# Kernel tuning notes

Hardware: AMD Instinct MI355X
Metric: run time of the kernel (lower is better)

The kernel has to match this reference:

```python
import math
import jax, jax.numpy as jnp
from jax import lax

D_MODEL = 1024
BATCH = 16
SEQ = 4096
DEPTH = 2

N_META = 16
BLOCK = 128
PAD_LEN = BLOCK - N_META
EPS = 1e-6
NEG_INF = -1e30

N_BRANCH = 4
D_BRANCH = 256

FOX_HEADS = 4
FOX_DH = 64

MLA_HEADS = 4
MLA_NOPE = 64
MLA_ROPE = 32
MLA_DV = 64
MLA_Q_RANK = 192
MLA_KV_RANK = 128
ROPE_BASE = 10000.0

GDN_HEADS = 4
GDN_DK = 64
GDN_DV = 64
GDN_CONV = 4
GDN_CHUNK = 64

LRU_WIDTH = 256
LRU_BLOCKS = 4
LRU_CONV = 4
LRU_C = 8.0

D_FF = 2816

OFF_FOX_QKV = 0
OFF_FOX_F = OFF_FOX_QKV + 3 * FOX_HEADS * FOX_DH
OFF_MLA_CQ = OFF_FOX_F + FOX_HEADS
OFF_MLA_CKV = OFF_MLA_CQ + MLA_Q_RANK
OFF_MLA_KR = OFF_MLA_CKV + MLA_KV_RANK
OFF_GDN_QKV = OFF_MLA_KR + MLA_ROPE
OFF_GDN_A = OFF_GDN_QKV + GDN_HEADS * (2 * GDN_DK + GDN_DV)
OFF_GDN_B = OFF_GDN_A + GDN_HEADS
OFF_GDN_G = OFF_GDN_B + GDN_HEADS
OFF_LRU = OFF_GDN_G + GDN_HEADS * GDN_DV
N_IN = OFF_LRU + LRU_WIDTH


def rmsnorm(x, g):
    xf = x.astype(jnp.float32)
    y = xf * lax.rsqrt(jnp.mean(xf * xf, axis=-1, keepdims=True) + EPS)
    return y.astype(x.dtype) * g


def l2norm(x):
    return x * lax.rsqrt(jnp.sum(x * x, axis=-1, keepdims=True) + EPS)


def swiglu(h, wi, wo):
    gu = h @ wi
    g, u = jnp.split(gu, 2, axis=-1)
    return (jax.nn.silu(g) * u) @ wo


def causal_dwconv(x, w):
    K, C = w.shape
    return lax.conv_general_dilated(
        x, w[:, None, :].astype(x.dtype), window_strides=(1,), padding=[(K - 1, 0)],
        dimension_numbers=('NWC', 'WIO', 'NWC'), feature_group_count=C)


def rope(x, cos, sin):
    half = x.shape[-1] // 2
    x1, x2 = x[..., :half], x[..., half:]
    return jnp.concatenate([x1 * cos - x2 * sin, x2 * cos + x1 * sin], axis=-1)


def blocked_causal_attention(q, k, v, scale, cum=None):
    B, H, T, dk = q.shape
    nb = T // BLOCK
    kpos = jnp.arange(T)
    key_ok = kpos >= PAD_LEN
    q_blocks = jnp.moveaxis(q.reshape(B, H, nb, BLOCK, dk), 2, 0)
    xs = (jnp.arange(nb), q_blocks)
    if cum is not None:
        xs = xs + (jnp.moveaxis(cum.reshape(B, H, nb, BLOCK), 2, 0),)

    def one_block(blk):
        i, q_i = blk[0], blk[1]
        s = jnp.einsum('bhqd,bhkd->bhqk', q_i, k, preferred_element_type=jnp.float32) * scale
        if cum is not None:
            s = s + blk[2][..., :, None] - cum[:, :, None, :]
        qpos = i * BLOCK + jnp.arange(BLOCK)
        mask = (kpos[None, :] <= qpos[:, None]) & key_ok[None, :]
        s = jnp.where(mask, s, NEG_INF)
        prob = jax.nn.softmax(s, axis=-1)
        return jnp.einsum('bhqk,bhkd->bhqd', prob.astype(v.dtype), v)

    out = lax.map(one_block, xs)
    return jnp.moveaxis(out, 0, 2).reshape(B, H, T, v.shape[-1])


def fox_branch(p, b_f):
    B, T, _ = p.shape
    qkv = p[..., OFF_FOX_QKV:OFF_FOX_F].reshape(B, T, 3, FOX_HEADS, FOX_DH)
    q = qkv[:, :, 0].transpose(0, 2, 1, 3)
    k = qkv[:, :, 1].transpose(0, 2, 1, 3)
    v = qkv[:, :, 2].transpose(0, 2, 1, 3)
    log_f = jax.nn.log_sigmoid((p[..., OFF_FOX_F:OFF_MLA_CQ] + b_f).astype(jnp.float32))
    cum = jnp.cumsum(log_f, axis=1).transpose(0, 2, 1)
    o = blocked_causal_attention(q, k, v, FOX_DH ** -0.5, cum)
    return o.transpose(0, 2, 1, 3).reshape(B, T, FOX_HEADS * FOX_DH)


def mla_branch(p, g_qn, w_q_up, g_kvn, w_kv_up, cos, sin):
    B, T, _ = p.shape
    cq = rmsnorm(p[..., OFF_MLA_CQ:OFF_MLA_CKV], g_qn)
    q = (cq @ w_q_up).reshape(B, T, MLA_HEADS, MLA_NOPE + MLA_ROPE)
    ckv = rmsnorm(p[..., OFF_MLA_CKV:OFF_MLA_KR], g_kvn)
    kv = (ckv @ w_kv_up).reshape(B, T, MLA_HEADS, MLA_NOPE + MLA_DV)
    k_rope = rope(p[..., OFF_MLA_KR:OFF_GDN_QKV], cos, sin)
    q_rope = rope(q[..., MLA_NOPE:], cos[:, None], sin[:, None])
    q = jnp.concatenate([q[..., :MLA_NOPE], q_rope], axis=-1)
    k = jnp.concatenate([kv[..., :MLA_NOPE],
                         jnp.broadcast_to(k_rope[:, :, None], (B, T, MLA_HEADS, MLA_ROPE))], axis=-1)
    v = kv[..., MLA_NOPE:]
    o = blocked_causal_attention(q.transpose(0, 2, 1, 3), k.transpose(0, 2, 1, 3),
                                 v.transpose(0, 2, 1, 3), (MLA_NOPE + MLA_ROPE) ** -0.5)
    return o.transpose(0, 2, 1, 3).reshape(B, T, MLA_HEADS * MLA_DV)


def gdn_branch(p, conv_w, a_log, dt_bias, g_on):
    B, T, _ = p.shape
    H, DK, DV, C = GDN_HEADS, GDN_DK, GDN_DV, GDN_CHUNK
    f32 = jnp.float32
    qkv = jax.nn.silu(causal_dwconv(p[..., OFF_GDN_QKV:OFF_GDN_A], conv_w)).astype(f32)
    q = l2norm(qkv[..., :H * DK].reshape(B, T, H, DK)) * DK ** -0.5
    k = l2norm(qkv[..., H * DK:2 * H * DK].reshape(B, T, H, DK))
    v = qkv[..., 2 * H * DK:].reshape(B, T, H, DV)
    beta = jax.nn.sigmoid(p[..., OFF_GDN_B:OFF_GDN_G].astype(f32))
    g = -jnp.exp(a_log.astype(f32)) * jax.nn.softplus(
        p[..., OFF_GDN_A:OFF_GDN_B].astype(f32) + dt_bias.astype(f32))
    nc = T // C

    def chunks(t):
        return jnp.moveaxis(t, 2, 1).reshape((B, H, nc, C) + t.shape[3:])

    q, k, v, beta, g = chunks(q), chunks(k), chunks(v), chunks(beta), chunks(g)
    G = jnp.cumsum(g, axis=-1)
    idx = jnp.arange(C)
    strict = idx[:, None] > idx[None, :]
    incl = idx[:, None] >= idx[None, :]
    decay = jnp.exp(jnp.where(incl, G[..., :, None] - G[..., None, :], NEG_INF))
    kb = k * beta[..., None]
    vb = v * beta[..., None]
    m = jnp.eye(C, dtype=f32) + jnp.where(
        strict, jnp.einsum('bhnik,bhnjk->bhnij', kb, k) * decay, 0.0)
    rhs = jnp.concatenate([kb * jnp.exp(G)[..., None], vb], axis=-1)
    sol = lax.linalg.triangular_solve(m, rhs, left_side=True, lower=True, unit_diagonal=True)
    w, u = sol[..., :DK], sol[..., DK:]
    qk = jnp.where(incl, jnp.einsum('bhnik,bhnjk->bhnij', q, k) * decay, 0.0)
    q_dec = q * jnp.exp(G)[..., None]
    k_dec = k * jnp.exp(G[..., -1:] - G)[..., None]
    g_last = jnp.exp(G[..., -1])
    xs = (jnp.moveaxis(q_dec, 2, 0), jnp.moveaxis(k_dec, 2, 0), jnp.moveaxis(w, 2, 0),
          jnp.moveaxis(u, 2, 0), jnp.moveaxis(qk, 2, 0), jnp.moveaxis(g_last, 2, 0))

    def step(S, inp):
        q_c, k_c, w_c, u_c, qk_c, gl_c = inp
        v_new = u_c - jnp.einsum('bhck,bhkv->bhcv', w_c, S)
        o_c = jnp.einsum('bhck,bhkv->bhcv', q_c, S) + jnp.einsum('bhij,bhjv->bhiv', qk_c, v_new)
        S = S * gl_c[..., None, None] + jnp.einsum('bhck,bhcv->bhkv', k_c, v_new)
        return S, o_c

    S0 = jnp.zeros((B, H, DK, DV), f32)
    _, o = lax.scan(step, S0, xs)
    o = jnp.moveaxis(o, 0, 2).reshape(B, H, T, DV).transpose(0, 2, 1, 3)
    gate = jax.nn.silu(p[..., OFF_GDN_G:OFF_LRU].astype(f32)).reshape(B, T, H, DV)
    o = rmsnorm(o, g_on) * gate
    return o.reshape(B, T, H * DV).astype(p.dtype)


def rglru_branch(p, valid, conv_w, conv_b, w_a, b_a, w_x, b_x, lam):
    B, T, _ = p.shape
    f32 = jnp.float32
    xr = causal_dwconv(p[..., OFF_LRU:N_IN], conv_w) + conv_b
    xr = jnp.where(valid[None, :, None], xr, 0)
    xb = xr.reshape(B, T, LRU_BLOCKS, LRU_WIDTH // LRU_BLOCKS)
    r = jax.nn.sigmoid(jnp.einsum('btni,nij->btnj', xb, w_a).reshape(B, T, LRU_WIDTH) + b_a).astype(f32)
    ig = jax.nn.sigmoid(jnp.einsum('btni,nij->btnj', xb, w_x).reshape(B, T, LRU_WIDTH) + b_x).astype(f32)
    log_a = -LRU_C * r * jax.nn.softplus(-lam.astype(f32))
    a = jnp.exp(log_a)
    b = jnp.sqrt(-jnp.expm1(2.0 * log_a)) * ig * xr.astype(f32)

    def combine(e1, e2):
        return (e1[0] * e2[0], e2[0] * e1[1] + e2[1])

    _, h = lax.associative_scan(combine, (a, b), axis=1)
    return h.astype(p.dtype)


def hybrid_mixer(u, valid, cos, sin, w_in, fox_bf, mla_gq, mla_wq, mla_gkv, mla_wkv,
                 gdn_conv, gdn_alog, gdn_dtb, gdn_gon, lru_conv, lru_conv_b, lru_wa, lru_ba,
                 lru_wx, lru_bx, lru_lam, w_gate, b_gate, w_branch, w_out):
    p = u @ w_in
    ys = (fox_branch(p, fox_bf),
          mla_branch(p, mla_gq, mla_wq, mla_gkv, mla_wkv, cos, sin),
          gdn_branch(p, gdn_conv, gdn_alog, gdn_dtb, gdn_gon),
          rglru_branch(p, valid, lru_conv, lru_conv_b, lru_wa, lru_ba, lru_wx, lru_bx, lru_lam))
    merged = jax.nn.sigmoid(u @ w_gate[0] + b_gate[0]) * (ys[0] @ w_branch[0])
    for n in range(1, N_BRANCH):
        merged = merged + jax.nn.sigmoid(u @ w_gate[n] + b_gate[n]) * (ys[n] @ w_branch[n])
    return merged @ w_out


def setup_inputs(seed: int = 0) -> dict:
    key = jax.random.key(seed)
    k = jax.random.split(key, 32)
    f32 = jnp.float32
    D, L, F = D_MODEL, DEPTH, D_FF

    def nrm(i, shape, scale):
        return scale * jax.random.normal(k[i], shape, f32)

    def gain(i, shape):
        return 1.0 + 0.02 * jax.random.normal(k[i], shape, f32)

    u_a = jax.random.uniform(k[22], (L, LRU_WIDTH), f32, 0.9, 0.999)
    a_base = u_a ** (1.0 / LRU_C)
    lru_lam = jnp.log(a_base) - jnp.log1p(-a_base)
    dt = jnp.exp(jax.random.uniform(k[14], (L, GDN_HEADS), f32, math.log(1e-3), math.log(1e-1)))
    gdn_dtb = dt + jnp.log(-jnp.expm1(-dt))
    gdn_alog = jnp.log(jax.random.uniform(k[13], (L, GDN_HEADS), f32, 1.0, 16.0))
    return {
        "x": nrm(0, (BATCH, SEQ, D), 1.0),
        "meta": nrm(1, (N_META, D), 1.0),
        "ln_ffn1": gain(2, (L, D)),
        "ffn1_wi": nrm(3, (L, D, 2 * F), D ** -0.5),
        "ffn1_wo": nrm(4, (L, F, D), F ** -0.5),
        "ln_mix": gain(5, (L, D)),
        "w_in": nrm(6, (L, D, N_IN), D ** -0.5),
        "fox_bf": 3.0 + nrm(7, (L, FOX_HEADS), 0.1),
        "mla_gq": gain(8, (L, MLA_Q_RANK)),
        "mla_wq": nrm(9, (L, MLA_Q_RANK, MLA_HEADS * (MLA_NOPE + MLA_ROPE)), MLA_Q_RANK ** -0.5),
        "mla_gkv": gain(10, (L, MLA_KV_RANK)),
        "mla_wkv": nrm(11, (L, MLA_KV_RANK, MLA_HEADS * (MLA_NOPE + MLA_DV)), MLA_KV_RANK ** -0.5),
# ... rest of the reference not shown
```

## Files before the change

### kernel.hip

```cpp
#include <hip/hip_runtime.h>
#include <hip/hip_cooperative_groups.h>
#include <cstdio>
#include <cstring>
namespace cg = cooperative_groups;

#ifndef SUBREP
#define SUBREP 0
#endif
#ifndef REP_MASK
#define REP_MASK 0
#endif
#ifndef GK_MASK
#define GK_MASK 0xff
#endif
#ifndef EN_MASK
#define EN_MASK 0xff
#endif
#ifndef ONE_LAUNCH
#define ONE_LAUNCH 1
#endif

#define LAS __attribute__((address_space(3)))
typedef unsigned short bf16_t;
typedef short bf16x8 __attribute__((ext_vector_type(8)));
typedef float f32x4 __attribute__((ext_vector_type(4)));
typedef float f32x16 __attribute__((ext_vector_type(16)));
typedef unsigned u32x4 __attribute__((ext_vector_type(4)));
typedef unsigned u32x2 __attribute__((ext_vector_type(2)));

constexpr int NB = 16, TT = 4224, NT = NB * TT, DM = 1024, FF = 2816, PADL = 112, PN = 2560;
constexpr int HR = NT / 2;
constexpr float EPS = 1e-6f, LOG2E = 1.4426950408889634f;
constexpr int NTHR = 512, LDS_BYTES = 131072;
constexpr int PC_FQ = 0, PC_FK = 256, PC_FV = 512, PC_CQ = 768, PC_CKV = 960, PC_KR = 1088, PC_GQ = 1120, PC_GK = 1376, PC_GV = 1632,
              PC_GG = 1888, PC_LRU = 2144, PC_FF = 2400, PC_GA = 2404, PC_GB = 2408;
constexpr size_t W_WI1 = 0, W_WO1 = W_WI1 + 5632ull * 1024 * 2, W_WI2 = W_WO1 + 1024ull * 2816 * 2, W_WO2 = W_WI2 + 5632ull * 1024 * 2,
                 W_WIN = W_WO2 + 1024ull * 2816 * 2, W_WUP = W_WIN + 2560ull * 1024 * 2, W_WG = W_WUP + 1024ull * 384 * 2,
                 W_WB = W_WG + 4096ull * 1024 * 2, W_WOUT = W_WB + 4096ull * 256 * 2, W_LAYER = W_WOUT + 1024ull * 1024 * 2;
constexpr size_t OFF_H = 0, OFF_W = OFF_H + (size_t)NT * DM * 4, OFF_UN = OFF_W + 2 * W_LAYER, OFF_BIG = OFF_UN + (size_t)NT * DM * 2,
                 OFF_REST = OFF_BIG + (size_t)NT * FF * 2;
constexpr size_t OFF_AMLA = OFF_REST, OFF_QM = OFF_AMLA + (size_t)NT * 384 * 2, OFF_KM = OFF_QM + (size_t)NT * 384 * 2,
                 OFF_CUM = OFF_KM + (size_t)NT * 384 * 2, OFF_ROPE = OFF_CUM + (size_t)NB * 4 * TT * 4, OFF_SS = OFF_ROPE + (size_t)TT * 32 * 4, WS_END = OFF_SS + (size_t)NT * 6 * 8;
constexpr size_t OFF_MERGED = OFF_REST;
constexpr size_t OFF_VTF = OFF_BIG + (size_t)NT * PN * 2;
static_assert(OFF_VTF + (size_t)NT * 256 * 2 <= OFF_REST, "vtf");
static_assert(WS_END <= (1ull << 30), "workspace");
constexpr size_t OO_YS = 0, OO_VM = OO_YS + (size_t)NT * 1024 * 2, OO_GW = OO_VM + (size_t)NT * 256 * 2,
                 OO_GU = OO_GW + (size_t)NB * 4 * 66 * 4096 * 2, OO_END = OO_GU + (size_t)NB * 4 * 66 * 4096 * 2;
static_assert(OO_END <= (size_t)NB * 4096 * 1024 * 4, "out scratch");

struct KP { const float* in[31]; char* ws; char* out; int lo, hi;
    __device__ __forceinline__ const float* inp(int i) const { return in[i]; } };
typedef KP KPA;

__device__ __forceinline__ unsigned cvt_pk_bf16(float lo, float hi) { unsigned r; asm("v_cvt_pk_bf16_f32 %0, %1, %2" : "=v"(r) : "v"(lo), "v"(hi)); return r; }
__device__ __forceinline__ bf16_t f2bf(float f) { return (bf16_t)(cvt_pk_bf16(f, 0.f) & 0xffffu); }
__device__ __forceinline__ float bf2f(bf16_t b) { return __uint_as_float(((unsigned)b) << 16); }
__device__ __forceinline__ float bflo(unsigned w) { return __uint_as_float(w << 16); }
__device__ __forceinline__ float bfhi(unsigned w) { return __uint_as_float(w & 0xffff0000u); }
__device__ __forceinline__ float sigmoidf_(float x) { return __builtin_amdgcn_rcpf(1.0f + __expf(-x)); }
__device__ __forceinline__ float siluf_(float x) { return x * sigmoidf_(x); }
__device__ __forceinline__ int otid() { int t = threadIdx.x; asm volatile("" : "+v"(t)); return t; }
__device__ __forceinline__ int obid() { return (int)blockIdx.x; }
__device__ __forceinline__ int ogdim() { return (int)gridDim.x; }
__device__ __forceinline__ float wave_sum(float v) {
#pragma unroll
    for (int o = 32; o >= 1; o >>= 1) v += __shfl_xor(v, o);
    return v;
}

namespace pg8 {
constexpr int BM = 256, BK = 64, HALF = 128, HTB = HALF * BK * 2, NXCD = 8, WGM = 8;
__device__ __forceinline__ int lds_byte(int r, int c) { const int st = (r >> 4) * 2 + (c >> 5), rr = r & 15, cc = c & 31, ob = rr * 64 + cc * 2; return st * 1024 + (ob ^ (((ob >> 9) & 1) << 5)); }
__device__ __forceinline__ void stage_rc(int b, int& R, int& C) { const int st = b / 1024, sb = b % 1024, swz = sb ^ (((sb >> 9) & 1) << 5); R = (st >> 1) * 16 + swz / 64; C = (st & 1) * 32 + (swz % 64) / 2; }
__device__ __forceinline__ int perm32(int rho) { const int n = rho >> 4, i = rho & 15; return 8 * (i >> 2) + 4 * n + (i & 3); }

__device__ __forceinline__ const char* uptr(const char* p) { const unsigned long long v = (unsigned long long)p;
    const unsigned lo = __builtin_amdgcn_readfirstlane((unsigned)v), hi = __builtin_amdgcn_readfirstlane((unsigned)(v >> 32)); return (const char*)(((unsigned long long)hi << 32) | lo); }
struct Unit { int pm, pn; const char* pa; const char* pb; };
struct Sched {
    int nM, nN, nwg, G, c, mode; const char* A; const char* B; size_t tA, tB;
    __device__ void init(int nM_, int nN_, int G_, int c_, int mode_, const void* A_, int lda, const void* B_, int ldb) {
        nM = nM_; nN = nN_; nwg = nM * nN; G = G_; c = c_; mode = mode_; A = (const char*)A_; B = (const char*)B_; tA = (size_t)BM * lda * 2; tB = (size_t)BM * ldb * 2; }
    __device__ bool next(int i, Unit& u) const {
        const long L = (long)i * G + c; if (L >= nwg) return false;
        int wgid = (int)L; { const int q = nwg / NXCD, r = nwg % NXCD, xcd = wgid % NXCD, off = wgid / NXCD; wgid = (xcd < r ? xcd * (q + 1) : r * (q + 1) + (xcd - r) * q) + off; }
        const int nig = WGM * nN, gid = wgid / nig, fm = gid * WGM, gsz = (nM - fm) < WGM ? (nM - fm) : WGM;
        u.pm = fm + ((wgid % nig) % gsz); u.pn = (wgid % nig) / gsz;
        if (mode == 0) { u.pa = A + (size_t)u.pm * tA; u.pb = B + (size_t)u.pn * tB; }
        else { const int g = u.pn >> 2, q = u.pn & 3; u.pa = A + (size_t)u.pm * tA + (size_t)g * 512; u.pb = B + (size_t)g * (1024ull * 256 * 2) + (size_t)q * tB; }
        return true;
    }
};

template <class Epi>
// ... 373 lines not shown
            for (int hh = 0; hh < 4; ++hh) { kr[hh * 96 + 64 + lane] = o1; kr[hh * 96 + 80 + lane] = o2; }
        }
    }
}
__device__ __forceinline__ void fox_cum_item(const KP& p, int l, LAS unsigned char* lds, int bh) {
    const int tid = otid(), wid = tid >> 6, lane = tid & 63;
    const int b = bh >> 2, h = bh & 3;
    const bf16_t* P = (const bf16_t*)(p.ws + OFF_BIG) + (size_t)b * TT * PN + PC_FF + h; float* cum = (float*)(p.ws + OFF_CUM) + (size_t)bh * TT;
    const float bf = p.inp(7)[l * 4 + h];
    LAS float* wtot = (LAS float*)lds;
    float v[9]; float run = 0.f;
#pragma unroll
    for (int e = 0; e < 9; ++e) { const int t = tid * 9 + e; float x = 0.f;
        if (t >= PADL && t < TT) { const float z = bf2f(P[(size_t)t * PN]) + bf; x = fminf(z, 0.f) - log1pf(expf(-fabsf(z))); }
        run += x; v[e] = run; }
    float inc = run;
#pragma unroll
    for (int o = 1; o < 64; o <<= 1) { const float u = __shfl_up(inc, o); if (lane >= o) inc += u; }
    __syncthreads();
    if (lane == 63) wtot[wid] = inc;
    __syncthreads();
    float off = inc - run;
#pragma unroll
    for (int w = 0; w < 8; ++w) if (w < wid) off += wtot[w];
#pragma unroll
    for (int e = 0; e < 9; ++e) { const int t = tid * 9 + e; if (t < TT) cum[t] = (off + v[e]) * LOG2E; }
    __syncthreads();
}

constexpr int GS = 72;
template <bool SWAP>
__device__ __forceinline__ f32x4 mma_nt(const LAS bf16_t* A, const LAS bf16_t* B, int ti, int tj, int lane, f32x4 acc) {
    const int fr = lane & 15, fq = lane >> 4;
#pragma unroll
    for (int ks = 0; ks < 2; ++ks) {
        const bf16x8 a = *(const LAS bf16x8*)(A + (ti * 16 + fr) * GS + ks * 32 + fq * 8);
        const bf16x8 b = *(const LAS bf16x8*)(B + (tj * 16 + fr) * GS + ks * 32 + fq * 8);
        acc = SWAP ? __builtin_amdgcn_mfma_f32_16x16x32_bf16(b, a, acc, 0, 0, 0) : __builtin_amdgcn_mfma_f32_16x16x32_bf16(a, b, acc, 0, 0, 0);
    }
    return acc;
}

__device__ __forceinline__ void lru_item(const KP& p, int l, LAS unsigned char* lds, int item) {
    const int tid = otid(), wid = tid >> 6, lane = tid & 63, j = tid & 63, tq = tid >> 6, fr = lane & 15, fq = lane >> 4;
    const int b = item >> 2, n = item & 3, c = n * 64 + j;
    const bf16_t* P = (const bf16_t*)(p.ws + OFF_BIG) + (size_t)b * TT * PN + PC_LRU + c;
    bf16_t* YS = (bf16_t*)(p.out + OO_YS) + (size_t)b * TT * 1024 + 768 + n * 64;
    LAS float* xs = (LAS float*)lds;
    LAS float* as = xs + 4096;
    LAS float* bs = as + 4096;
    LAS bf16_t* Xb = (LAS bf16_t*)(bs + 4096);
    LAS bf16_t* WaT = Xb + 64 * GS;
    LAS bf16_t* WxT = WaT + 64 * GS;
    const float* cw = p.inp(16) + (size_t)l * 4 * 256;
    const float w0 = cw[c], w1 = cw[256 + c], w2 = cw[512 + c], w3 = cw[768 + c], cb = p.inp(17)[l * 256 + c];
    __syncthreads();
    { const float* WA = p.inp(18) + ((size_t)(l * 4 + n)) * 4096; const float* WX = p.inp(20) + ((size_t)(l * 4 + n)) * 4096;
      for (int e = tid; e < 4096; e += NTHR) { const int i = e >> 6, jj = e & 63; WaT[jj * GS + i] = f2bf(WA[e]); WxT[jj * GS + i] = f2bf(WX[e]); } }
    for (int e = tid; e < 64 * 64; e += NTHR) YS[(size_t)(e >> 6) * 1024 + (e & 63)] = 0;
    float gba[2], gbx[2], gc[2];
#pragma unroll
    for (int q = 0; q < 2; ++q) { const int ch = n * 64 + ((wid * 2 + q) & 3) * 16 + fr;
        gba[q] = p.inp(19)[l * 256 + ch]; gbx[q] = p.inp(21)[l * 256 + ch]; gc[q] = -8.0f * log1pf(expf(-p.inp(22)[l * 256 + ch])); }
    float hst = 0.f;
    bf16_t xr_[11];
#define LRU_LOAD(t0_) do { const int tb_ = (t0_) + tq * 8; _Pragma("unroll") for (int e = 0; e < 11; ++e) xr_[e] = P[(size_t)(tb_ - 3 + e) * PN]; } while (0)
    LRU_LOAD(64);
    for (int t0 = 64; t0 < TT; t0 += 64) {
        {
            float x[11];
#pragma unroll
            for (int e = 0; e < 11; ++e) x[e] = bf2f(xr_[e]);
#pragma unroll
            for (int e = 0; e < 8; ++e) { float xr = cb + w0 * x[e] + w1 * x[e + 1] + w2 * x[e + 2] + w3 * x[e + 3]; if (t0 + tq * 8 + e < PADL) xr = 0.f;
                xs[(tq * 8 + e) * 64 + j] = xr; Xb[(tq * 8 + e) * GS + j] = f2bf(xr); }
        }
        if (t0 + 64 < TT) LRU_LOAD(t0 + 64);
        __syncthreads();
#pragma unroll
        for (int q = 0; q < 2; ++q) { const int tile = wid * 2 + q, ti = tile >> 2, tj = tile & 3;
            const f32x4 ca = mma_nt<false>(Xb, WaT, ti, tj, lane, (f32x4){0.f, 0.f, 0.f, 0.f});
            const f32x4 cx = mma_nt<false>(Xb, WxT, ti, tj, lane, (f32x4){0.f, 0.f, 0.f, 0.f});
#pragma unroll
            for (int e = 0; e < 4; ++e) { const int idx = (ti * 16 + 4 * fq + e) * 64 + tj * 16 + fr;
                const float r = sigmoidf_(ca[e] + gba[q]), ig = sigmoidf_(cx[e] + gbx[q]);
                const float la = gc[q] * r, x2 = 2.0f * la;
                const float om = (x2 > -0.25f) ? -x2 * (1.0f + x2 * (0.5f + x2 * (0.16666667f + x2 * (0.041666668f + x2 * (0.0083333338f + x2 * 0.0013888889f))))) : 1.0f - __expf(x2);
                as[idx] = __expf(la); bs[idx] = __builtin_sqrtf(om) * ig * xs[idx]; }
        }
        __syncthreads();
        if (wid == 0) {
#pragma unroll 8
            for (int t = 0; t < 64; ++t) { hst = as[t * 64 + lane] * hst + bs[t * 64 + lane]; YS[(size_t)(t0 + t) * 1024 + lane] = f2bf(hst); }
        }
    }
#undef LRU_LOAD
    __syncthreads();
}

__device__ __forceinline__ void gdn_gates_v(float araw, float braw, float A, float dtb, int lane, LAS float* betas, LAS float* Gs) {
    const float z = araw + dtb; const float spz = fmaxf(z, 0.f) + log1pf(expf(-fabsf(z)));
    float g = -A * spz;
#pragma unroll
    for (int o = 1; o < 64; o <<= 1) { const float u = __shfl_up(g, o); if (lane >= o) g += u; }
    betas[lane] = 1.0f / (1.0f + expf(-braw)); Gs[lane] = g;
}

__device__ __forceinline__ void gdn_pre_pair(const KP& p, int l, LAS unsigned char* lds, int pair) {
    const int tid = otid(), hf = tid >> 8, lt = tid & 255, wl = lt >> 6, lane = tid & 63, fr = lane & 15, fq = lane >> 4;
    const int cid = pair * 2 + hf, n = cid % 66, bh = cid / 66, b = bh >> 2, h = bh & 3, t0 = n * 64;
    const bool act = n != 0;
    bf16_t* GW = (bf16_t*)(p.out + OO_GW) + (size_t)cid * 4096; bf16_t* GU = (bf16_t*)(p.out + OO_GU) + (size_t)cid * 4096;
    LAS float* Kf = (LAS float*)(lds + hf * 61440);
    LAS float* Vf = Kf + 4096;
    LAS float* Mm = Vf + 4096;
    LAS float* betas = Mm + 4096; LAS float* Gs = betas + 64;
    LAS bf16_t* Kc = (LAS bf16_t*)(Gs + 64);
    const bf16_t* Pb = (const bf16_t*)(p.ws + OFF_BIG) + (size_t)b * TT * PN;
    const float* cw = p.inp(12) + (size_t)l * 4 * 768;
    __syncthreads();
    if (act) {
        const int ch = lt & 63, tq = lt >> 6, tb = t0 + tq * 16;
#pragma unroll
        for (int kv = 0; kv < 2; ++kv) {
            const bf16_t* P = Pb + (kv ? PC_GV : PC_GK) + h * 64 + ch; const float* w = cw + (kv ? 512 : 256) + h * 64 + ch; LAS float* dst = kv ? Vf : Kf;
            const float w0 = w[0], w1 = w[768], w2 = w[1536], w3 = w[2304];
            float x[19];
#pragma unroll
            for (int e = 0; e < 19; ++e) x[e] = bf2f(P[(size_t)(tb - 3 + e) * PN]);
#pragma unroll
            for (int e = 0; e < 16; ++e) dst[(tq * 16 + e) * 64 + ch] = siluf_(w0 * x[e] + w1 * x[e + 1] + w2 * x[e + 2] + w3 * x[e + 3]);
        }
        if (wl == 0) { const bf16_t* pr = Pb + (size_t)(t0 + lane) * PN;
            gdn_gates_v(bf2f(pr[PC_GA + h]), bf2f(pr[PC_GB + h]), expf(p.inp(13)[l * 4 + h]), p.inp(14)[l * 4 + h], lane, betas, Gs); }
    }
    __syncthreads();
    if (act) {
        const int row = lt >> 2, seg = lt & 3; float v[16]; float ss = 0.f;
#pragma unroll
        for (int e = 0; e < 16; ++e) { v[e] = Kf[row * 64 + seg * 16 + e]; ss += v[e] * v[e]; }
        ss += __shfl_xor(ss, 1); ss += __shfl_xor(ss, 2);
        const float rs = rsqrtf(ss + EPS);
#pragma unroll
        for (int e = 0; e < 16; ++e) { v[e] *= rs; Kf[row * 64 + seg * 16 + e] = v[e]; }
#pragma unroll
        for (int q = 0; q < 2; ++q) { u32x4 w; w.x = cvt_pk_bf16(v[8 * q], v[8 * q + 1]); w.y = cvt_pk_bf16(v[8 * q + 2], v[8 * q + 3]); w.z = cvt_pk_bf16(v[8 * q + 4], v[8 * q + 5]); w.w = cvt_pk_bf16(v[8 * q + 6], v[8 * q + 7]);
            *(LAS u32x4*)(Kc + row * GS + seg * 16 + q * 8) = w; }
    }
    __syncthreads();
    if (act) {
#pragma unroll
        for (int q = 0; q < 4; ++q) { const int tile = wl * 4 + q, ti = tile >> 2, tj = tile & 3;
            const f32x4 d = mma_nt<false>(Kc, Kc, ti, tj, lane, (f32x4){0.f, 0.f, 0.f, 0.f});
            const int i = tj * 16 + fr, j0 = ti * 16 + 4 * fq; const float bi = betas[i], gi = Gs[i];
            f32x4 o;
#pragma unroll
            for (int e = 0; e < 4; ++e) { const int jj = j0 + e; o[e] = (i > jj) ? bi * d[e] * __expf(gi - Gs[jj]) : 0.f; }
            *(LAS f32x4*)(Mm + i * 64 + j0) = o; }
    }
    __syncthreads();
    if (act && lt < 128) {
        const int col = lt & 63; const bool isw = lt < 64;
        float s[64];
#pragma unroll
        for (int i = 0; i < 64; ++i) {
            const float bi = betas[i];
            float r = isw ? Kf[i * 64 + col] * bi * __expf(Gs[i]) : Vf[i * 64 + col] * bi;
#pragma unroll
            for (int j4 = 0; j4 < (i + 3) / 4; ++j4) { const f32x4 mv = *(const LAS f32x4*)(Mm + i * 64 + j4 * 4);
#pragma unroll
                for (int e = 0; e < 4; ++e) if (j4 * 4 + e < i) r -= mv[e] * s[j4 * 4 + e]; }
            s[i] = r;
            if (isw) GW[i * 64 + col] = f2bf(r);
        }
        if (!isw) {
#pragma unroll
            for (int q = 0; q < 8; ++q) { u32x4 w; w.x = cvt_pk_bf16(s[q * 8], s[q * 8 + 1]); w.y = cvt_pk_bf16(s[q * 8 + 2], s[q * 8 + 3]); w.z = cvt_pk_bf16(s[q * 8 + 4], s[q * 8 + 5]); w.w = cvt_pk_bf16(s[q * 8 + 6], s[q * 8 + 7]);
                *(u32x4*)(GU + col * 64 + q * 8) = w; }
        }
    }
}

__device__ __forceinline__ void gdn_scan_item(const KP& p, int l, LAS unsigned char* lds, int bh) {
    const int tid = otid(), wid = tid >> 6, lane = tid & 63, fr = lane & 15, fq = lane >> 4;
    const int b = bh >> 2, h = bh & 3;
    LAS float* Qf = (LAS float*)lds;
    LAS float* Kf = Qf + 4096;
    LAS float* betas = Kf + 4096; LAS float* Gs = betas + 64;
    LAS bf16_t* Qc = (LAS bf16_t*)(Gs + 64);
    LAS bf16_t* Kc = Qc + 64 * GS; LAS bf16_t* QD = Kc + 64 * GS; LAS bf16_t* KDT = QD + 64 * GS; LAS bf16_t* QK = KDT + 64 * GS;
    LAS bf16_t* Wc = QK + 64 * GS; LAS bf16_t* ST = Wc + 64 * GS; LAS bf16_t* VNT = ST + 64 * GS; LAS bf16_t* UT = VNT + 64 * GS;
    const bf16_t* Pb = (const bf16_t*)(p.ws + OFF_BIG) + (size_t)b * TT * PN;
    const float* cw = p.inp(12) + (size_t)l * 4 * 768;
    bf16_t* YS = (bf16_t*)(p.out + OO_YS) + (size_t)b * TT * 1024 + 512 + h * 64;
    const float* gon = p.inp(15) + l * 64;
    const int ch = tid & 63, tq = tid >> 6, row = tid >> 3, seg = tid & 7;
    const float wq0 = cw[h * 64 + ch], wq1 = cw[768 + h * 64 + ch], wq2 = cw[1536 + h * 64 + ch], wq3 = cw[2304 + h * 64 + ch];
    const float wk0 = cw[256 + h * 64 + ch], wk1 = cw[768 + 256 + h * 64 + ch], wk2 = cw[1536 + 256 + h * 64 + ch], wk3 = cw[2304 + 256 + h * 64 + ch];
    const float Adec = expf(p.inp(13)[l * 4 + h]), dtb = p.inp(14)[l * 4 + h];
    const bf16_t* Pq = Pb + PC_GQ + h * 64 + ch; const bf16_t* Pk = Pb + PC_GK + h * 64 + ch;
    const bf16_t* GWb = (const bf16_t*)(p.out + OO_GW) + (size_t)bh * 66 * 4096 + row * 64 + seg * 8;
    const bf16_t* GUb = (const bf16_t*)(p.out + OO_GU) + (size_t)bh * 66 * 4096 + row * 64 + seg * 8;
    __syncthreads();
    for (int e = tid; e < 64 * GS / 2; e += NTHR) ((LAS unsigned*)ST)[e] = 0u;
    for (int e = tid; e < 64 * 16; e += NTHR) *(u32x2*)(YS + (size_t)(e >> 4) * 1024 + (e & 15) * 4) = (u32x2){0u, 0u};
    f32x4 Sacc[2] = {(f32x4){0.f, 0.f, 0.f, 0.f}, (f32x4){0.f, 0.f, 0.f, 0.f}};
    bf16_t xq[11], xk[11]; u32x4 wreg, ureg; bf16_t araw = 0, braw = 0; u32x2 ggn[4], ggc[4];
#pragma unroll
    for (int tv = 0; tv < 4; ++tv) { ggn[tv] = (u32x2){0u, 0u}; ggc[tv] = (u32x2){0u, 0u}; }
#define GDN_LOAD(n_) do { const int t0_ = (n_) * 64, tb_ = t0_ + tq * 8; \
        _Pragma("unroll") for (int e = 0; e < 11; ++e) { xq[e] = Pq[(size_t)(tb_ - 3 + e) * PN]; xk[e] = Pk[(size_t)(tb_ - 3 + e) * PN]; } \
        wreg = *(const u32x4*)(GWb + (size_t)(n_) * 4096); ureg = *(const u32x4*)(GUb + (size_t)(n_) * 4096); \
        if (wid == 0) { const bf16_t* pr_ = Pb + (size_t)(t0_ + lane) * PN; araw = pr_[PC_GA + h]; braw = pr_[PC_GB + h]; } \
        if (wid < 4) { const bf16_t* gp_ = Pb + (size_t)(t0_ + wid * 16 + fr) * PN + PC_GG + h * 64 + 4 * fq; \
            _Pragma("unroll") for (int tv = 0; tv < 4; ++tv) ggn[tv] = *(const u32x2*)(gp_ + tv * 16); } } while (0)
    GDN_LOAD(1);
    for (int n = 1; n < 66; ++n) {
        const int t0 = n * 64;
        {
            float x[11];
#pragma unroll
            for (int e = 0; e < 11; ++e) x[e] = bf2f(xq[e]);
#pragma unroll
            for (int e = 0; e < 8; ++e) Qf[(tq * 8 + e) * 64 + ch] = siluf_(wq0 * x[e] + wq1 * x[e + 1] + wq2 * x[e + 2] + wq3 * x[e + 3]);
#pragma unroll
            for (int e = 0; e < 11; ++e) x[e] = bf2f(xk[e]);
#pragma unroll
            for (int e = 0; e < 8; ++e) Kf[(tq * 8 + e) * 64 + ch] = siluf_(wk0 * x[e] + wk1 * x[e + 1] + wk2 * x[e + 2] + wk3 * x[e + 3]);
            if (wid == 0) gdn_gates_v(bf2f(araw), bf2f(braw), Adec, dtb, lane, betas, Gs);
            *(LAS u32x4*)(Wc + row * GS + seg * 8) = wreg; *(LAS u32x4*)(UT + row * GS + seg * 8) = ureg;
#pragma unroll
            for (int tv = 0; tv < 4; ++tv) ggc[tv] = ggn[tv];
        }
        if (n + 1 < 66) GDN_LOAD(n + 1);
        __syncthreads();
        {
            float q[8], k[8]; float sq = 0.f, sk = 0.f;
#pragma unroll
            for (int e = 0; e < 8; ++e) { q[e] = Qf[row * 64 + seg * 8 + e]; k[e] = Kf[row * 64 + seg * 8 + e]; sq += q[e] * q[e]; sk += k[e] * k[e]; }
            sq += __shfl_xor(sq, 1); sq += __shfl_xor(sq, 2); sq += __shfl_xor(sq, 4);
            sk += __shfl_xor(sk, 1); sk += __shfl_xor(sk, 2); sk += __shfl_xor(sk, 4);
            const float rq = rsqrtf(sq + EPS) * 0.125f, rk = rsqrtf(sk + EPS);
            const float g = Gs[row], eg = __expf(g), ekd = __expf(Gs[63] - g);
#pragma unroll
            for (int e = 0; e < 8; ++e) { q[e] *= rq; k[e] *= rk; }
            u32x4 w; w.x = cvt_pk_bf16(q[0], q[1]); w.y = cvt_pk_bf16(q[2], q[3]); w.z = cvt_pk_bf16(q[4], q[5]); w.w = cvt_pk_bf16(q[6], q[7]);
            *(LAS u32x4*)(Qc + row * GS + seg * 8) = w;
            w.x = cvt_pk_bf16(q[0] * eg, q[1] * eg); w.y = cvt_pk_bf16(q[2] * eg, q[3] * eg); w.z = cvt_pk_bf16(q[4] * eg, q[5] * eg); w.w = cvt_pk_bf16(q[6] * eg, q[7] * eg);
            *(LAS u32x4*)(QD + row * GS + seg * 8) = w;
            w.x = cvt_pk_bf16(k[0], k[1]); w.y = cvt_pk_bf16(k[2], k[3]); w.z = cvt_pk_bf16(k[4], k[5]); w.w = cvt_pk_bf16(k[6], k[7]);
            *(LAS u32x4*)(Kc + row * GS + seg * 8) = w;
#pragma unroll
            for (int e = 0; e < 8; ++e) KDT[(seg * 8 + e) * GS + row] = f2bf(k[e] * ekd);
        }
        __syncthreads();
        {
#pragma unroll
            for (int q = 0; q < 2; ++q) { const int tile = wid * 2 + q, ti = tile >> 2, tj = tile & 3;
                const f32x4 d = mma_nt<true>(Qc, Kc, ti, tj, lane, (f32x4){0.f, 0.f, 0.f, 0.f});
                const int i = ti * 16 + fr, j0 = tj * 16 + 4 * fq; const float gi = Gs[i];
                float o[4];
#pragma unroll
                for (int e = 0; e < 4; ++e) { const int jj = j0 + e; o[e] = (i >= jj) ? d[e] * __expf(gi - Gs[jj]) : 0.f; }
                u32x2 w; w.x = cvt_pk_bf16(o[0], o[1]); w.y = cvt_pk_bf16(o[2], o[3]);
                *(LAS u32x2*)(QK + i * GS + j0) = w; }
#pragma unroll
            for (int q = 0; q < 2; ++q) { const int tile = wid * 2 + q, ti = tile >> 2, tj = tile & 3;
                const f32x4 d = mma_nt<false>(Wc, ST, ti, tj, lane, (f32x4){0.f, 0.f, 0.f, 0.f});
                const int dv = tj * 16 + fr, c0 = ti * 16 + 4 * fq;
                const u32x2 uu = *(const LAS u32x2*)(UT + dv * GS + c0);
                u32x2 w; w.x = cvt_pk_bf16(bflo(uu.x) - d[0], bfhi(uu.x) - d[1]); w.y = cvt_pk_bf16(bflo(uu.y) - d[2], bfhi(uu.y) - d[3]);
                *(LAS u32x2*)(VNT + dv * GS + c0) = w; }
        }
        __syncthreads();
        {
            const float gl = __expf(Gs[63]);
            if (wid < 4) {
                f32x4 o[4];
#pragma unroll
                for (int tv = 0; tv < 4; ++tv) { o[tv] = mma_nt<true>(QD, ST, wid, tv, lane, (f32x4){0.f, 0.f, 0.f, 0.f}); o[tv] = mma_nt<true>(QK, VNT, wid, tv, lane, o[tv]); }
                float ss = 0.f;
#pragma unroll
                for (int tv = 0; tv < 4; ++tv) ss += o[tv][0] * o[tv][0] + o[tv][1] * o[tv][1] + o[tv][2] * o[tv][2] + o[tv][3] * o[tv][3];
                ss += __shfl_xor(ss, 16); ss += __shfl_xor(ss, 32);
                const float rs = rsqrtf(ss * (1.0f / 64.0f) + EPS);
                const int t = t0 + wid * 16 + fr;
#pragma unroll
                for (int tv = 0; tv < 4; ++tv) { const int dv = tv * 16 + 4 * fq;
                    const u32x2 gg = ggc[tv]; const f32x4 gn = *(const f32x4*)(gon + dv);
                    u32x2 w; w.x = cvt_pk_bf16(o[tv][0] * rs * gn[0] * siluf_(bflo(gg.x)), o[tv][1] * rs * gn[1] * siluf_(bfhi(gg.x)));
                    w.y = cvt_pk_bf16(o[tv][2] * rs * gn[2] * siluf_(bflo(gg.y)), o[tv][3] * rs * gn[3] * siluf_(bfhi(gg.y)));
                    if (t < PADL) { w.x = 0u; w.y = 0u; }
                    *(u32x2*)(YS + (size_t)t * 1024 + dv) = w; }
            }
#pragma unroll
            for (int q = 0; q < 2; ++q) { const int tile = wid * 2 + q, ti = tile >> 2, tj = tile & 3;
                Sacc[q] = mma_nt<false>(KDT, VNT, ti, tj, lane, Sacc[q] * gl); }
        }
        __syncthreads();
#pragma unroll
        for (int q = 0; q < 2; ++q) { const int tile = wid * 2 + q, ti = tile >> 2, tj = tile & 3;
            u32x2 w; w.x = cvt_pk_bf16(Sacc[q][0], Sacc[q][1]); w.y = cvt_pk_bf16(Sacc[q][2], Sacc[q][3]);
            *(LAS u32x2*)(ST + (tj * 16 + fr) * GS + ti * 16 + 4 * fq) = w; }
    }
#undef GDN_LOAD
    __syncthreads();
}

__device__ __forceinline__ int vt_pos(int t) { return (t & ~15) + 8 * ((t >> 2) & 1) + 4 * ((t >> 3) & 1) + (t & 3); }
template <int DK, bool FOX>
__device__ __forceinline__ void attn_item(LAS unsigned char* lds, const bf16_t* Qp, int ldq, const bf16_t* Kp, int ldk, const bf16_t* Vp  ,
                          const float* cum2, const float* rope, float c1, bf16_t* Op, int qt) {
    constexpr int KST = DK + 8, NDS = DK / 16, KPIECES = 64 * DK / 8, BUFB = 64 * KST * 2 + 64 * 72 * 2 + 256;
    const int tid = otid(), wid = tid >> 6, lane = tid & 63, qi = lane & 31, half = lane >> 5;
    const int q0 = qt * 256 + wid * 32, tq = q0 + qi;
    const bool wact = q0 < TT;
    bf16x8 qf[NDS];
#pragma unroll
    for (int ds = 0; ds < NDS; ++ds) qf[ds] = (tq < TT) ? *(const bf16x8*)(Qp + (size_t)tq * ldq + ds * 16 + 8 * half) : (bf16x8){0, 0, 0, 0, 0, 0, 0, 0};
    if (!FOX) {
        const int tr = tq < TT ? tq : TT - 1;
        const float* cs = rope + tr * 16 + 8 * half; const float* sn = rope + TT * 16 + tr * 16 + 8 * half;
        u32x4 a = *(u32x4*)&qf[NDS - 2], b = *(u32x4*)&qf[NDS - 1];
        unsigned aw[4] = {a.x, a.y, a.z, a.w}, bw[4] = {b.x, b.y, b.z, b.w};
#pragma unroll
        for (int e = 0; e < 4; ++e) { const float c0 = cs[2 * e], c1_ = cs[2 * e + 1], s0_ = sn[2 * e], s1_ = sn[2 * e + 1];
            const float x1l = bflo(aw[e]), x1h = bfhi(aw[e]), x2l = bflo(bw[e]), x2h = bfhi(bw[e]);
            aw[e] = cvt_pk_bf16(x1l * c0 - x2l * s0_, x1h * c1_ - x2h * s1_); bw[e] = cvt_pk_bf16(x2l * c0 + x1l * s0_, x2h * c1_ + x1h * s1_); }
        a = (u32x4){aw[0], aw[1], aw[2], aw[3]}; b = (u32x4){bw[0], bw[1], bw[2], bw[3]};
        qf[NDS - 2] = *(bf16x8*)&a; qf[NDS - 1] = *(bf16x8*)&b;
    }
    const float cq = FOX ? cum2[tq < TT ? tq : TT - 1] : 0.f;
    f32x16 o0, o1;
#pragma unroll
    for (int r = 0; r < 16; ++r) { o0[r] = 0.f; o1[r] = 0.f; }
    float mrow = -1e30f, lrow = 0.f;
    const int jmax = (4 * qt + 3) < 65 ? (4 * qt + 3) : 65;
    const int jw = (q0 + 31) >> 6;
    u32x4 kr0, kr1, vr; float cr = 0.f;
    const int kkey0 = tid / (DK / 8), kseg0 = tid % (DK / 8), kkey1 = (tid + 512) / (DK / 8), kseg1 = (tid + 512) % (DK / 8);
    const int vd = tid >> 3, vseg = tid & 7;
#define ATT_PREFETCH(j) do { const size_t kb_ = (size_t)(j) * 64; \
// ... 108 lines not shown
}

constexpr int NPL = 13, NPH = 2 + 2 * NPL;

template <int ph>
__device__ __forceinline__ void run_phase(const KP& p, LAS unsigned char* lds) {
    const int G = ogdim(), c = obid();
    char* ws = p.ws;
    int kind = -1, l = 0;
    int s = -1;
    if (ph == 0) { if (EN_MASK & 1) phase_prep(p, lds); phase_rmsnorm(p, nullptr, 2); return; }
    if (ph == NPH - 1) { phase_rmsnorm(p, p.inp(30), 3); return; }
    l = (ph - 1) / NPL; s = (ph - 1) % NPL;
    const char* W = ws + OFF_W + (size_t)l * W_LAYER;
    pg8::ssq_t* SSb = (pg8::ssq_t*)(ws + OFF_SS);
    const pg8::ssq_t* SS = SSb + (size_t)NT * ((s == 0) ? 3 * l : (s == 11) ? 3 * l + 2 : 3 * l + 1);
    pg8::ssq_t* SSw = SSb + (size_t)NT * ((s == 1) ? 3 * l + 1 : (s == 10) ? 3 * l + 2 : (3 * l + 3) % 6);
    pg8::Sched S;
    const void* gA = nullptr; const void* gB = nullptr; int gK = 0, lda = 0, ldb = 0, half = 0; float alpha = 0.f;
    switch (s) {
    case 0: kind = 0; gA = ws + OFF_UN; gB = W + W_WI1; break;
    case 11: kind = 0; gA = ws + OFF_UN; gB = W + W_WI2; break;
    case 1: kind = 1; gA = ws + OFF_BIG; gB = W + W_WO1; gK = FF; lda = FF; ldb = FF; alpha = 0.5f; break;
    case 12: kind = 1; gA = ws + OFF_BIG; gB = W + W_WO2; gK = FF; lda = FF; ldb = FF; alpha = 0.5f; break;
    case 10: kind = 1; gA = ws + OFF_MERGED; gB = W + W_WOUT; gK = DM; lda = DM; ldb = DM; alpha = 1.0f; break;
    case 2: kind = 2; break;
    case 3: {
        phase_mla_pre(p, l);
        if (c >= 128 && c < 192) fox_cum_item(p, l, lds, c - 128);
        if (c < 64) { if (EN_MASK & 2) lru_item(p, l, lds, c); }
        else if (EN_MASK & 4) { for (int pr = c - 64; pr < NB * 4 * 33; pr += G - 64) gdn_pre_pair(p, l, lds, pr); }
        return; }
    case 4: kind = 3; break;
    case 5: if (EN_MASK & 8) phase_attn(p, lds, c, G, 2); return;
    case 6: kind = 4; half = 0; break;
    case 8: kind = 4; half = 1; break;
    case 7: kind = 5; half = 0; break;
    case 9: kind = 5; half = 1; break;
    default: return;
    }
    if (!(EN_MASK & 32)) return;
    if (!((GK_MASK >> kind) & 1)) return;
    switch (kind) {
    case 0: if ((GK_MASK >> 0) & 1) { S.init(NT / 256, 2 * FF / 256, G, c, 0, gA, DM, gB, DM); pg8::EpiSwiglu E{(bf16_t*)(ws + OFF_BIG), SS}; pg8::gemm_phase(lds, DM, DM, DM, S, E); break; }
    case 1: if ((GK_MASK >> 1) & 1) { S.init(NT / 256, DM / 256, G, c, 0, gA, lda, gB, ldb); pg8::EpiResid E{(float*)(ws + OFF_H), alpha, (bf16_t*)(ws + OFF_UN), SSw}; pg8::gemm_phase(lds, gK, lda, ldb, S, E); break; }
    case 2: if ((GK_MASK >> 2) & 1) { S.init(NT / 256, PN / 256, G, c, 0, ws + OFF_UN, DM, W + W_WIN, DM); pg8::EpiBf16 E{(bf16_t*)(ws + OFF_BIG), PN, 0, (bf16_t*)(ws + OFF_VTF), SS}; pg8::gemm_phase(lds, DM, DM, DM, S, E); break; }
    case 3: if ((GK_MASK >> 3) & 1) {
              if (c < 64) { if (EN_MASK & 16) gdn_scan_item(p, l, lds, c); }
              else { S.init(NT / 256, 4, G - 64, c - 64, 0, ws + OFF_AMLA, 384, W + W_WUP, 384);
                  pg8::EpiMlaUp E{(bf16_t*)(ws + OFF_QM), (bf16_t*)(ws + OFF_KM), (bf16_t*)(p.out + OO_VM)}; pg8::gemm_phase(lds, 384, 384, 384, S, E);
                  __syncthreads();
                  if (EN_MASK & 8) phase_attn(p, lds, c - 64, G - 64, 1); }
              break; }
    case 4: if ((GK_MASK >> 4) & 1) { S.init(HR / 256, 16, G, c, 1, p.out + OO_YS + (size_t)half * HR * 1024 * 2, 1024, W + W_WB, 256);
              pg8::EpiBf16 E{(bf16_t*)(ws + OFF_BIG), 1024, 1, nullptr, nullptr}; pg8::gemm_phase(lds, 256, 1024, 256, S, E); break; }
    case 5: if ((GK_MASK >> 5) & 1) { S.init(HR / 256, 16, G, c, 0, ws + OFF_UN + (size_t)half * HR * DM * 2, DM, W + W_WG, DM);
              pg8::EpiGate E{(bf16_t*)(ws + OFF_MERGED), (const bf16_t*)(ws + OFF_BIG), p.inp(24) + (size_t)l * 4 * DM, half * HR, SS}; pg8::gemm_phase(lds, DM, DM, DM, S, E); break; }
    default: break;
    }
}

template <int PH>
__device__ __forceinline__ void run_all(const KP& p, LAS unsigned char* lds) {
    if constexpr (PH < NPH) {
        run_phase<PH>(p, lds);
        if constexpr (PH >= 1 && PH < NPH - 1 && ((REP_MASK >> ((PH - 1) % NPL)) & 1)) { cg::this_grid().sync(); run_phase<PH>(p, lds); }
        if constexpr (PH + 1 < NPH) cg::this_grid().sync();
        run_all<PH + 1>(p, lds);
    }
}
__global__ void __launch_bounds__(NTHR, 2) mega_kernel(KPA pa) {
    extern __shared__ __attribute__((aligned(16))) unsigned char smem[];
    LAS unsigned char* lds = (LAS unsigned char*)smem;
    KP p;
#pragma unroll
    for (int i = 0; i < 31; ++i) p.in[i] = pa.in[i];
    p.ws = pa.ws; p.out = pa.out; p.lo = 0; p.hi = 0;
    run_all<0>(p, lds);
}

extern "C" void kernel_launch(void* const* d_in, const int* in_sizes, int n_in, void* d_out, int out_size, void* d_ws, size_t ws_size, hipStream_t stream) {
    static int grid = 0;
    if (grid == 0) {
        if (n_in != 31 || ws_size < WS_END) { fprintf(stderr, "kernel_launch: unexpected n_in %d / ws %zu (need %zu)\n", n_in, ws_size, (size_t)WS_END); grid = -1; return; }
        int dev = 0, cus = 0, per_cu = 0;
        hipGetDevice(&dev); hipDeviceGetAttribute(&cus, hipDeviceAttributeMultiprocessorCount, dev);
        if (hipFuncSetAttribute((const void*)mega_kernel, hipFuncAttributeMaxDynamicSharedMemorySize, LDS_BYTES) != hipSuccess) { fprintf(stderr, "kernel_launch: hipFuncSetAttribute failed\n"); grid = -1; return; }
        if (hipOccupancyMaxActiveBlocksPerMultiprocessor(&per_cu, (const void*)mega_kernel, NTHR, LDS_BYTES) != hipSuccess || per_cu < 1) { fprintf(stderr, "kernel_launch: occupancy query says %d\n", per_cu); per_cu = 1; }
        (void)hipGetLastError();
        grid = cus;
    }
    if (grid < 0) return;
    KPA a; memset(&a, 0, sizeof(a));
    for (int i = 0; i < 31; ++i) a.in[i] = (const float*)d_in[i];
    a.ws = (char*)d_ws; a.out = (char*)d_out;
    a.lo = 0; a.hi = NPH;
    void* args[] = {&a};
    hipError_t e = hipLaunchCooperativeKernel((const void*)mega_kernel, dim3(grid), dim3(NTHR), args, LDS_BYTES, stream);
    if (e != hipSuccess) fprintf(stderr, "cooperative launch failed: %s (grid %d)\n", hipGetErrorString(e), grid);
}
```

Before: 11.13 ms.

## Replace grid syncs with atomic counter barrier, parallelize LRU scan, rework GDN solve

Replaces cooperative-groups grid syncs after the first phase with a custom monotonic atomic-counter barrier, to cut per-phase barrier cost. Splits the RG-LRU chunk recurrence across all 8 waves using segment products plus a carry combine, where one wave used to walk it serially. Rewrites the GDN triangular solve in column-oriented forward substitution with a transposed mask layout, hoists the gate-norm vector load out of the chunk loop, and splits the gated-half GEMM unevenly (128/136 tiles). The custom barrier relies on relaxed atomics plus fences and drops the REP_MASK repeat path.

```diff
diff --git a/kernel.hip b/kernel.hip
--- a/kernel.hip
+++ b/kernel.hip
@@ -29,7 +29,8 @@
 typedef unsigned u32x2 __attribute__((ext_vector_type(2)));
 
 constexpr int NB = 16, TT = 4224, NT = NB * TT, DM = 1024, FF = 2816, PADL = 112, PN = 2560;
-constexpr int HR = NT / 2;
+constexpr int HR0 = 128 * 256, HR = 136 * 256;
+static_assert(HR0 + HR == NT, "halves");
 constexpr float EPS = 1e-6f, LOG2E = 1.4426950408889634f;
 constexpr int NTHR = 512, LDS_BYTES = 131072;
 constexpr int PC_FQ = 0, PC_FK = 256, PC_FV = 512, PC_CQ = 768, PC_CKV = 960, PC_KR = 1088, PC_GQ = 1120, PC_GK = 1376, PC_GV = 1632,
@@ -40,7 +41,7 @@
 constexpr size_t OFF_H = 0, OFF_W = OFF_H + (size_t)NT * DM * 4, OFF_UN = OFF_W + 2 * W_LAYER, OFF_BIG = OFF_UN + (size_t)NT * DM * 2,
                  OFF_REST = OFF_BIG + (size_t)NT * FF * 2;
 constexpr size_t OFF_AMLA = OFF_REST, OFF_QM = OFF_AMLA + (size_t)NT * 384 * 2, OFF_KM = OFF_QM + (size_t)NT * 384 * 2,
-                 OFF_CUM = OFF_KM + (size_t)NT * 384 * 2, OFF_ROPE = OFF_CUM + (size_t)NB * 4 * TT * 4, OFF_SS = OFF_ROPE + (size_t)TT * 32 * 4, WS_END = OFF_SS + (size_t)NT * 6 * 8;
+                 OFF_CUM = OFF_KM + (size_t)NT * 384 * 2, OFF_ROPE = OFF_CUM + (size_t)NB * 4 * TT * 4, OFF_SS = OFF_ROPE + (size_t)TT * 32 * 4, OFF_CTR = OFF_SS + (size_t)NT * 6 * 8, WS_END = OFF_CTR + 256;
 constexpr size_t OFF_MERGED = OFF_REST;
 constexpr size_t OFF_VTF = OFF_BIG + (size_t)NT * PN * 2;
 static_assert(OFF_VTF + (size_t)NT * 256 * 2 <= OFF_REST, "vtf");
@@ -520,6 +521,8 @@
     LAS bf16_t* Xb = (LAS bf16_t*)(bs + 4096);
     LAS bf16_t* WaT = Xb + 64 * GS;
     LAS bf16_t* WxT = WaT + 64 * GS;
+    LAS float* segA = (LAS float*)(WxT + 64 * GS);
+    LAS float* segH = segA + 512;
     const float* cw = p.inp(16) + (size_t)l * 4 * 256;
     const float w0 = cw[c], w1 = cw[256 + c], w2 = cw[512 + c], w3 = cw[768 + c], cb = p.inp(17)[l * 256 + c];
     __syncthreads();
@@ -557,9 +560,18 @@
                 as[idx] = __expf(la); bs[idx] = __builtin_sqrtf(om) * ig * xs[idx]; }
         }
         __syncthreads();
-        if (wid == 0) {
-#pragma unroll 8
-            for (int t = 0; t < 64; ++t) { hst = as[t * 64 + lane] * hst + bs[t * 64 + lane]; YS[(size_t)(t0 + t) * 1024 + lane] = f2bf(hst); }
+        {
+            float hl[8], pl[8]; float P = 1.0f, Hh = 0.f;
+#pragma unroll
+            for (int e = 0; e < 8; ++e) { const float a = as[(wid * 8 + e) * 64 + lane], bb = bs[(wid * 8 + e) * 64 + lane]; Hh = a * Hh + bb; P *= a; hl[e] = Hh; pl[e] = P; }
+            segA[wid * 64 + lane] = P; segH[wid * 64 + lane] = Hh;
+            __syncthreads();
+            float carry = hst, full = hst;
+#pragma unroll
+            for (int w = 0; w < 8; ++w) { const float sa = segA[w * 64 + lane], sh = segH[w * 64 + lane]; full = sa * full + sh; if (w < wid) carry = full; }
+            hst = full;
+#pragma unroll
+            for (int e = 0; e < 8; ++e) YS[(size_t)(t0 + wid * 8 + e) * 1024 + lane] = f2bf(hl[e] + pl[e] * carry);
         }
     }
 #undef LRU_LOAD
@@ -620,28 +632,30 @@
 #pragma unroll
         for (int q = 0; q < 4; ++q) { const int tile = wl * 4 + q, ti = tile >> 2, tj = tile & 3;
             const f32x4 d = mma_nt<false>(Kc, Kc, ti, tj, lane, (f32x4){0.f, 0.f, 0.f, 0.f});
-            const int i = tj * 16 + fr, j0 = ti * 16 + 4 * fq; const float bi = betas[i], gi = Gs[i];
+            const int j = tj * 16 + fr, i0 = ti * 16 + 4 * fq; const float gj = Gs[j];
             f32x4 o;
 #pragma unroll
-            for (int e = 0; e < 4; ++e) { const int jj = j0 + e; o[e] = (i > jj) ? bi * d[e] * __expf(gi - Gs[jj]) : 0.f; }
-            *(LAS f32x4*)(Mm + i * 64 + j0) = o; }
+            for (int e = 0; e < 4; ++e) { const int i = i0 + e; o[e] = (i > j) ? betas[i] * d[e] * __expf(Gs[i] - gj) : 0.f; }
+            *(LAS f32x4*)(Mm + j * 64 + i0) = o; }
     }
     __syncthreads();
     if (act && lt < 128) {
         const int col = lt & 63; const bool isw = lt < 64;
         float s[64];
 #pragma unroll
-        for (int i = 0; i < 64; ++i) {
-            const float bi = betas[i];
-            float r = isw ? Kf[i * 64 + col] * bi * __expf(Gs[i]) : Vf[i * 64 + col] * bi;
-#pragma unroll
-            for (int j4 = 0; j4 < (i + 3) / 4; ++j4) { const f32x4 mv = *(const LAS f32x4*)(Mm + i * 64 + j4 * 4);
-#pragma unroll
-                for (int e = 0; e < 4; ++e) if (j4 * 4 + e < i) r -= mv[e] * s[j4 * 4 + e]; }
-            s[i] = r;
-            if (isw) GW[i * 64 + col] = f2bf(r);
-        }
-        if (!isw) {
+        for (int i = 0; i < 64; ++i) s[i] = isw ? Kf[i * 64 + col] * betas[i] * __expf(Gs[i]) : Vf[i * 64 + col] * betas[i];
+#pragma unroll
+        for (int j = 0; j < 63; ++j) {
+            const float sj = s[j];
+#pragma unroll
+            for (int i4 = (j + 1) / 4; i4 < 16; ++i4) { const f32x4 mv = *(const LAS f32x4*)(Mm + j * 64 + i4 * 4);
+#pragma unroll
+                for (int e = 0; e < 4; ++e) if (i4 * 4 + e > j) s[i4 * 4 + e] -= mv[e] * sj; }
+        }
+        if (isw) {
+#pragma unroll
+            for (int i = 0; i < 64; ++i) GW[i * 64 + col] = f2bf(s[i]);
+        } else {
 #pragma unroll
             for (int q = 0; q < 8; ++q) { u32x4 w; w.x = cvt_pk_bf16(s[q * 8], s[q * 8 + 1]); w.y = cvt_pk_bf16(s[q * 8 + 2], s[q * 8 + 3]); w.z = cvt_pk_bf16(s[q * 8 + 4], s[q * 8 + 5]); w.w = cvt_pk_bf16(s[q * 8 + 6], s[q * 8 + 7]);
                 *(u32x4*)(GU + col * 64 + q * 8) = w; }
@@ -682,6 +696,9 @@
         if (wid == 0) { const bf16_t* pr_ = Pb + (size_t)(t0_ + lane) * PN; araw = pr_[PC_GA + h]; braw = pr_[PC_GB + h]; } \
         if (wid < 4) { const bf16_t* gp_ = Pb + (size_t)(t0_ + wid * 16 + fr) * PN + PC_GG + h * 64 + 4 * fq; \
             _Pragma("unroll") for (int tv = 0; tv < 4; ++tv) ggn[tv] = *(const u32x2*)(gp_ + tv * 16); } } while (0)
+    f32x4 gnv[4];
+#pragma unroll
+    for (int tv = 0; tv < 4; ++tv) gnv[tv] = *(const f32x4*)(gon + tv * 16 + 4 * fq);
     GDN_LOAD(1);
     for (int n = 1; n < 66; ++n) {
         const int t0 = n * 64;
@@ -755,7 +772,7 @@
                 const int t = t0 + wid * 16 + fr;
 #pragma unroll
                 for (int tv = 0; tv < 4; ++tv) { const int dv = tv * 16 + 4 * fq;
-                    const u32x2 gg = ggc[tv]; const f32x4 gn = *(const f32x4*)(gon + dv);
+                    const u32x2 gg = ggc[tv]; const f32x4 gn = gnv[tv];
                     u32x2 w; w.x = cvt_pk_bf16(o[tv][0] * rs * gn[0] * siluf_(bflo(gg.x)), o[tv][1] * rs * gn[1] * siluf_(bfhi(gg.x)));
                     w.y = cvt_pk_bf16(o[tv][2] * rs * gn[2] * siluf_(bflo(gg.y)), o[tv][3] * rs * gn[3] * siluf_(bfhi(gg.y)));
                     if (t < PADL) { w.x = 0u; w.y = 0u; }
@@ -970,20 +987,30 @@
                   __syncthreads();
                   if (EN_MASK & 8) phase_attn(p, lds, c - 64, G - 64, 1); }
               break; }
-    case 4: if ((GK_MASK >> 4) & 1) { S.init(HR / 256, 16, G, c, 1, p.out + OO_YS + (size_t)half * HR * 1024 * 2, 1024, W + W_WB, 256);
+    case 4: if ((GK_MASK >> 4) & 1) { S.init((half ? HR : HR0) / 256, 16, G, c, 1, p.out + OO_YS + (size_t)half * HR0 * 1024 * 2, 1024, W + W_WB, 256);
               pg8::EpiBf16 E{(bf16_t*)(ws + OFF_BIG), 1024, 1, nullptr, nullptr}; pg8::gemm_phase(lds, 256, 1024, 256, S, E); break; }
-    case 5: if ((GK_MASK >> 5) & 1) { S.init(HR / 256, 16, G, c, 0, ws + OFF_UN + (size_t)half * HR * DM * 2, DM, W + W_WG, DM);
-              pg8::EpiGate E{(bf16_t*)(ws + OFF_MERGED), (const bf16_t*)(ws + OFF_BIG), p.inp(24) + (size_t)l * 4 * DM, half * HR, SS}; pg8::gemm_phase(lds, DM, DM, DM, S, E); break; }
+    case 5: if ((GK_MASK >> 5) & 1) { S.init((half ? HR : HR0) / 256, 16, G, c, 0, ws + OFF_UN + (size_t)half * HR0 * DM * 2, DM, W + W_WG, DM);
+              pg8::EpiGate E{(bf16_t*)(ws + OFF_MERGED), (const bf16_t*)(ws + OFF_BIG), p.inp(24) + (size_t)l * 4 * DM, half * HR0, SS}; pg8::gemm_phase(lds, DM, DM, DM, S, E); break; }
     default: break;
     }
 }
 
+__device__ __forceinline__ void grid_bar(unsigned* ctr, unsigned target) {
+    __syncthreads();
+    if (threadIdx.x == 0) {
+        __threadfence();
+        __hip_atomic_fetch_add(ctr, 1u, __ATOMIC_RELAXED, __HIP_MEMORY_SCOPE_AGENT);
+        while (__hip_atomic_load(ctr, __ATOMIC_RELAXED, __HIP_MEMORY_SCOPE_AGENT) < target) __builtin_amdgcn_s_sleep(1);
+        __threadfence();
+    }
+    __syncthreads();
+}
 template <int PH>
 __device__ __forceinline__ void run_all(const KP& p, LAS unsigned char* lds) {
     if constexpr (PH < NPH) {
         run_phase<PH>(p, lds);
-        if constexpr (PH >= 1 && PH < NPH - 1 && ((REP_MASK >> ((PH - 1) % NPL)) & 1)) { cg::this_grid().sync(); run_phase<PH>(p, lds); }
-        if constexpr (PH + 1 < NPH) cg::this_grid().sync();
+        if constexpr (PH == 0) { if (blockIdx.x == 0 && threadIdx.x == 0) { *(unsigned*)(p.ws + OFF_CTR) = 0u; __threadfence(); } cg::this_grid().sync(); }
+        else if constexpr (PH + 1 < NPH) grid_bar((unsigned*)(p.ws + OFF_CTR), (unsigned)PH * gridDim.x);
         run_all<PH + 1>(p, lds);
     }
 }
```

New measurement: 10.88 ms. 1.02x faster.
